# Kernel tuning notes

Hardware: AMD Instinct MI355X
Metric: run time of the kernel (lower is better)

The kernel has to match this reference:

```python
"""Bidirectional hybrid encoder trunk: 2 layers of a Griffin-style parallel-branch block.

Each layer: RMSNorm -> ONE combined input projection whose columns are split among
  (A) grouped-query attention (8 q heads / 2 kv heads, head_dim 64) with per-head RMS-normalised
      q/k and 2-D axial rotary positions, bidirectional, swept in 128-query blocks;
  (B) 2-D neighbourhood attention (8 heads, head_dim 64) over the GRID_W-wide token grid with a
      min(8, ROWS) x 16 clamped window, keys/values gathered per grid row, learned 2-D relative bias;
  plus a SiLU gate path per branch (Mamba-style widening) and one sigmoid merge gate per branch.
Each branch is projected to D_MODEL, the branches are merged by per-channel sigmoid gates and a
single output projection is added to the residual stream. 16 learned meta tokens are prepended
before layer 0 and dropped after the final RMSNorm.

Inputs:  x (BATCH, SEQ, D_MODEL) float32 and per-layer parameters stacked on a leading DEPTH axis.
Output:  (BATCH, SEQ, D_MODEL).
"""
import jax, jax.numpy as jnp
from jax import lax

D_MODEL = 1024
BATCH = 8
SEQ = 4096
DEPTH = 2

GRID_W = 64
N_META = 16
HEAD_DIM = 64
ATTN_HEADS = 8
ATTN_KV_HEADS = 2
ATTN_GROUP = ATTN_HEADS // ATTN_KV_HEADS
ATTN_WIDTH = ATTN_HEADS * HEAD_DIM
ATTN_KV_WIDTH = ATTN_KV_HEADS * HEAD_DIM
NA_HEADS = 8
NA_WIDTH = NA_HEADS * HEAD_DIM
NA_KH_MAX = 8
NA_KW = 16
Q_BLOCK = 128
ROPE_THETA = 10000.0
EPS = 1e-6
IN_SPLITS = (ATTN_WIDTH, ATTN_KV_WIDTH, ATTN_KV_WIDTH, ATTN_WIDTH,
             NA_WIDTH, NA_WIDTH, NA_WIDTH, NA_WIDTH, D_MODEL, D_MODEL)
IN_COLS = ATTN_WIDTH * 2 + ATTN_KV_WIDTH * 2 + NA_WIDTH * 4 + D_MODEL * 2


def rms_norm(x, g):
    xf = x.astype(jnp.float32)
    y = xf * lax.rsqrt(jnp.mean(xf * xf, axis=-1, keepdims=True) + EPS)
    return (y * g.astype(jnp.float32)).astype(x.dtype)


def split_cols(p):
    outs, off = [], 0
    for w in IN_SPLITS:
        outs.append(p[..., off:off + w])
        off += w
    return outs


def axial_rope_tables(n_real):
    """cos/sin (L, HEAD_DIM): dims [0:32] rotate by grid row, [32:64] by grid column.
    Meta tokens sit at axial position (0, 0)."""
    t = jnp.arange(n_real, dtype=jnp.int32)
    zeros = jnp.zeros((N_META,), jnp.int32)
    row = jnp.concatenate([zeros, t // GRID_W]).astype(jnp.float32)
    col = jnp.concatenate([zeros, t % GRID_W]).astype(jnp.float32)
    axis_dim = HEAD_DIM // 2
    inv = ROPE_THETA ** (-jnp.arange(0, axis_dim, 2, dtype=jnp.float32) / axis_dim)
    ang_r = row[:, None] * inv[None]
    ang_c = col[:, None] * inv[None]
    ang = jnp.concatenate([ang_r, ang_r, ang_c, ang_c], axis=-1)
    return jnp.cos(ang), jnp.sin(ang)


def apply_axial_rope(x, cos, sin):
    axis_dim = HEAD_DIM // 2
    q4 = axis_dim // 2
    xf = x.astype(jnp.float32)
    xr, xc = xf[..., :axis_dim], xf[..., axis_dim:]
    rot = jnp.concatenate([-xr[..., q4:], xr[..., :q4], -xc[..., q4:], xc[..., :q4]], axis=-1)
    return (xf * cos[None, :, None, :] + rot * sin[None, :, None, :]).astype(x.dtype)


def gqa_attention(q, k, v):
    """q (B,L,H,hd), k/v (B,L,KV,hd); bidirectional; meta queries form their own leading block."""
    b, l = q.shape[:2]
    n = l - N_META
    scale = HEAD_DIM ** -0.5

    def attend(qb):
        s = jnp.einsum('bqkgd,bskd->bkgqs', qb, k).astype(jnp.float32) * scale
        p = jax.nn.softmax(s, axis=-1).astype(v.dtype)
        return jnp.einsum('bkgqs,bskd->bqkgd', p, v)

    qg = q.reshape(b, l, ATTN_KV_HEADS, ATTN_GROUP, HEAD_DIM)
    o_meta = attend(qg[:, :N_META])
    q_blocks = qg[:, N_META:].reshape(b, n // Q_BLOCK, Q_BLOCK, ATTN_KV_HEADS, ATTN_GROUP, HEAD_DIM)
    q_blocks = q_blocks.transpose(1, 0, 2, 3, 4, 5)
    o_real = lax.map(attend, q_blocks).transpose(1, 0, 2, 3, 4, 5)
    o_real = o_real.reshape(b, n, ATTN_KV_HEADS, ATTN_GROUP, HEAD_DIM)
    return jnp.concatenate([o_meta, o_real], axis=1).reshape(b, l, ATTN_WIDTH)


def neighbourhood_attention(q, k, v, rpb):
    """q/k/v (B,L,H,hd); rpb (H, 2*NA_KH_MAX-1, 2*NA_KW-1).
    Grid queries: clamped kh x NA_KW window of grid neighbours (+ relative bias) plus the meta keys.
    Meta queries: meta keys only."""
    b, l = q.shape[:2]
    n = l - N_META
    rows = n // GRID_W
    kh = min(NA_KH_MAX, rows)
    scale = HEAD_DIM ** -0.5
    qm, km, vm = q[:, :N_META], k[:, :N_META], v[:, :N_META]

    s_mm = jnp.einsum('bqhd,bmhd->bhqm', qm, km).astype(jnp.float32) * scale
    o_meta = jnp.einsum('bhqm,bmhd->bqhd', jax.nn.softmax(s_mm, axis=-1).astype(v.dtype), vm)

    qg = q[:, N_META:].reshape(b, rows, GRID_W, NA_HEADS, HEAD_DIM)
    kg = k[:, N_META:].reshape(b, rows, GRID_W, NA_HEADS, HEAD_DIM)
    vg = v[:, N_META:].reshape(b, rows, GRID_W, NA_HEADS, HEAD_DIM)

    r = jnp.arange(rows)
    row_start = jnp.clip(r - kh // 2, 0, rows - kh)
    row_bias_idx = row_start[:, None] + jnp.arange(kh)[None] - r[:, None] + NA_KH_MAX - 1
    c = jnp.arange(GRID_W)
    col_start = jnp.clip(c - NA_KW // 2, 0, GRID_W - NA_KW)
    col_idx = col_start[:, None] + jnp.arange(NA_KW)[None]
    col_bias_idx = col_idx - c[:, None] + NA_KW - 1
    rpb_cols = rpb[:, :, col_bias_idx]

    def row_step(args):
        q_row, rs, rbi = args
        k_band = lax.dynamic_slice_in_dim(kg, rs, kh, axis=1)
        v_band = lax.dynamic_slice_in_dim(vg, rs, kh, axis=1)
        k_win = k_band[:, :, col_idx]
        v_win = v_band[:, :, col_idx]
        s_win = jnp.einsum('bchd,bicjhd->bhcij', q_row, k_win).astype(jnp.float32) * scale
        bias = rpb_cols[:, rbi].transpose(0, 2, 1, 3)
        s_win = s_win + bias[None].astype(jnp.float32)
        s_meta = jnp.einsum('bchd,bmhd->bhcm', q_row, km).astype(jnp.float32) * scale
        s = jnp.concatenate([s_win.reshape(b, NA_HEADS, GRID_W, kh * NA_KW), s_meta], axis=-1)
        p = jax.nn.softmax(s, axis=-1).astype(v.dtype)
        p_win = p[..., :kh * NA_KW].reshape(b, NA_HEADS, GRID_W, kh, NA_KW)
        p_meta = p[..., kh * NA_KW:]
        return (jnp.einsum('bhcij,bicjhd->bchd', p_win, v_win)
                + jnp.einsum('bhcm,bmhd->bchd', p_meta, vm))

    o_rows = lax.map(row_step, (qg.transpose(1, 0, 2, 3, 4), row_start, row_bias_idx))
    o_real = o_rows.transpose(1, 0, 2, 3, 4).reshape(b, n, NA_WIDTH)
    return jnp.concatenate([o_meta.reshape(b, N_META, NA_WIDTH), o_real], axis=1)


def hybrid_layer(x, norm_g, w_in, q_norm_g, k_norm_g, rpb, w_o_attn, w_o_na, w_out, cos, sin):
    b, l, _ = x.shape
    h = rms_norm(x, norm_g)
    proj = jnp.einsum('bld,de->ble', h, w_in)
    qa, ka, va, za, qb, kb, vb, zb, ga, gb = split_cols(proj)

    qa = apply_axial_rope(rms_norm(qa.reshape(b, l, ATTN_HEADS, HEAD_DIM), q_norm_g), cos, sin)
    ka = apply_axial_rope(rms_norm(ka.reshape(b, l, ATTN_KV_HEADS, HEAD_DIM), k_norm_g), cos, sin)
    va = va.reshape(b, l, ATTN_KV_HEADS, HEAD_DIM)
    oa = gqa_attention(qa, ka, va) * jax.nn.silu(za)

    qb = qb.reshape(b, l, NA_HEADS, HEAD_DIM)
    kb = kb.reshape(b, l, NA_HEADS, HEAD_DIM)
    vb = vb.reshape(b, l, NA_HEADS, HEAD_DIM)
    ob = neighbourhood_attention(qb, kb, vb, rpb) * jax.nn.silu(zb)

    ya = jnp.einsum('ble,ed->bld', oa, w_o_attn)
    yb = jnp.einsum('ble,ed->bld', ob, w_o_na)
    mixed = jax.nn.sigmoid(ga) * ya + jax.nn.sigmoid(gb) * yb
    return x + jnp.einsum('bld,de->ble', mixed, w_out)


def setup_inputs(seed: int = 0) -> dict:
    key = jax.random.key(seed)
    ks = jax.random.split(key, 12)
    f32 = jnp.float32
    x = jax.random.normal(ks[0], (BATCH, SEQ, D_MODEL), f32)
    meta_tokens = jax.random.normal(ks[1], (N_META, D_MODEL), f32)
    norm_g = 1.0 + 0.05 * jax.random.normal(ks[2], (DEPTH, D_MODEL), f32)
    w_in = jax.random.normal(ks[3], (DEPTH, D_MODEL, IN_COLS), f32) * D_MODEL ** -0.5
    q_norm_g = 1.0 + 0.05 * jax.random.normal(ks[4], (DEPTH, HEAD_DIM), f32)
    k_norm_g = 1.0 + 0.05 * jax.random.normal(ks[5], (DEPTH, HEAD_DIM), f32)
    na_rpb = 0.1 * jax.random.normal(ks[6], (DEPTH, NA_HEADS, 2 * NA_KH_MAX - 1, 2 * NA_KW - 1), f32)
    w_o_attn = jax.random.normal(ks[7], (DEPTH, ATTN_WIDTH, D_MODEL), f32) * ATTN_WIDTH ** -0.5
    w_o_na = jax.random.normal(ks[8], (DEPTH, NA_WIDTH, D_MODEL), f32) * NA_WIDTH ** -0.5
    w_out = jax.random.normal(ks[9], (DEPTH, D_MODEL, D_MODEL), f32) * D_MODEL ** -0.5
    final_norm_g = 1.0 + 0.05 * jax.random.normal(ks[10], (D_MODEL,), f32)
    return {"x": x, "meta_tokens": meta_tokens, "norm_g": norm_g, "w_in": w_in,
            "q_norm_g": q_norm_g, "k_norm_g": k_norm_g, "na_rpb": na_rpb,
            "w_o_attn": w_o_attn, "w_o_na": w_o_na, "w_out": w_out,
            "final_norm_g": final_norm_g}


def reference(x, meta_tokens, norm_g, w_in, q_norm_g, k_norm_g, na_rpb, w_o_attn, w_o_na, w_out, final_norm_g):
    b, s, _ = x.shape
    meta = jnp.broadcast_to(meta_tokens[None].astype(x.dtype), (b, N_META, D_MODEL))
    h = jnp.concatenate([meta, x], axis=1)
    cos, sin = axial_rope_tables(s)
    for i in range(DEPTH):
        h = hybrid_layer(h, norm_g[i], w_in[i], q_norm_g[i], k_norm_g[i], na_rpb[i],
                         w_o_attn[i], w_o_na[i], w_out[i], cos, sin)
    h = rms_norm(h, final_norm_g)
    return h[:, N_META:]
```

## Files before the change

### kernel.hip

```cpp
#include <hip/hip_runtime.h>
#include <cstdio>
#include <cstdint>
#include <cmath>

typedef unsigned short bf16_t;
typedef short bf16x8 __attribute__((ext_vector_type(8)));
typedef float f32x4 __attribute__((ext_vector_type(4)));
typedef unsigned u32x4 __attribute__((ext_vector_type(4)));
typedef unsigned u32x2 __attribute__((ext_vector_type(2)));

constexpr int DM = 1024, NB = 8, SEQ = 4096, NMETA = 16;
constexpr int NREAL = NB * SEQ;
constexpr int NTOK = NREAL + NB * NMETA;
constexpr int MPAD = 33024;
constexpr int INC = 5376;
constexpr int KVROWS = 4160;
constexpr float EPS = 1e-6f;
constexpr float LOG2E = 1.4426950408889634f;
constexpr float C2 = 0.125f * LOG2E;
constexpr int C_QA = 0, C_KA = 512, C_VA = 640, C_ZA = 768, C_QB = 1280, C_KB = 1792, C_VB = 2304, C_ZB = 2816, C_GA = 3328, C_GB = 4352;

constexpr size_t MiB = 1u << 20;
constexpr size_t WS_CTL = 0, WS_ROPE = 1 * MiB, WS_HM = 3 * MiB;
constexpr size_t WS_WIN_N = 4 * MiB, WS_WIN_P = 25 * MiB, WS_WOA = 46 * MiB, WS_WOB = 48 * MiB, WS_WOUT = 50 * MiB, WS_WOC = 54 * MiB, WS_WOUT_P = 58 * MiB;
// ... 631 lines not shown
  kf[4]=*(const __attribute__((address_space(3))) bf16x8*)(kp+4096); kf[5]=*(const __attribute__((address_space(3))) bf16x8*)(kp+4608);
  kf[6]=*(const __attribute__((address_space(3))) bf16x8*)(kp+6144); kf[7]=*(const __attribute__((address_space(3))) bf16x8*)(kp+6656);
}
__device__ __forceinline__ void kload2(bf16x8*kf,lds_cptr kp,int j){ kf[2*j]=*(const __attribute__((address_space(3))) bf16x8*)(kp+j*2048); kf[2*j+1]=*(const __attribute__((address_space(3))) bf16x8*)(kp+j*2048+512); }
__device__ __forceinline__ s16x4 vtr(lds_cptr p){ return __builtin_bit_cast(s16x4,__builtin_amdgcn_ds_read_tr16_b64_v4i16((__attribute__((address_space(3))) v4i16_t*)p)); }
__device__ __forceinline__ float rowmax(const f32x16&p0,const f32x16&p1){
  float a=max3f(p0[0],p0[1],p1[0]),b=max3f(p0[2],p0[3],p1[1]);a=max3f(a,p1[2],p1[3]);
  #pragma unroll
  for(int r=4;r<16;r+=4){a=max3f(a,p0[r],p0[r+1]);b=max3f(b,p0[r+2],p0[r+3]);a=max3f(a,p1[r],p1[r+1]);b=max3f(b,p1[r+2],p1[r+3]);}
  const float m=max2f(a,b);
  auto rr=__builtin_amdgcn_permlane32_swap(__float_as_uint(m),__float_as_uint(m),false,false);
  return max2f(__uint_as_float(rr[0]),__uint_as_float(rr[1]));
}
__device__ __forceinline__ void pv(f32x16*o,int vb,bf16x8 pa0,bf16x8 pa1,bf16x8 pa2,bf16x8 pa3){
  #pragma unroll
  for(int d0=0;d0<2;++d0){s16x4 lo[4],hi[4];
    #pragma unroll
    for(int ks=0;ks<4;++ks){
      asm volatile("ds_read_b64_tr_b16 %0,%1 offset:%c2":"=&v"(lo[ks]):"v"(vb),"i"(d0*4096+ks*1024):"memory");
      asm volatile("ds_read_b64_tr_b16 %0,%1 offset:%c2":"=&v"(hi[ks]):"v"(vb),"i"(d0*4096+ks*1024+512):"memory");}
    asm volatile("s_waitcnt lgkmcnt(0)":::"memory");SBAR();
    #define PK(k) (bf16x8){lo[k][0],lo[k][1],lo[k][2],lo[k][3],hi[k][0],hi[k][1],hi[k][2],hi[k][3]}
    o[d0]=__builtin_amdgcn_mfma_f32_32x32x16_bf16(pa0,PK(0),o[d0],0,0,0);
    o[d0]=__builtin_amdgcn_mfma_f32_32x32x16_bf16(pa1,PK(1),o[d0],0,0,0);
    o[d0]=__builtin_amdgcn_mfma_f32_32x32x16_bf16(pa2,PK(2),o[d0],0,0,0);
    o[d0]=__builtin_amdgcn_mfma_f32_32x32x16_bf16(pa3,PK(3),o[d0],0,0,0);
    #undef PK
  }
}

#ifndef ATTN_STORE16
#define ATTN_STORE16(p,v) (*(u32x4*)(p)=(v))
#endif
struct AttnPtrs { const bf16* Q; const bf16* K; const bf16* V; bf16* Z; const float* rpb; };
template<int THRL,int KIND,int NT> __device__ __forceinline__ void attn_unit(int b,int h,int blk,bool meta,const AttnPtrs&P,char*shm){
  int tid_=threadIdx.x; asm volatile("":"+v"(tid_));
  const int tid=tid_,lane=tid&63,r32=lane&31,hi=lane>>5; const int wid=__builtin_amdgcn_readfirstlane(tid>>6);
  const int wsrc=(KIND==0&&meta)?(wid&1):wid;
  int tok0,hrow0; const int NHK=(KIND==2)?8:2;
  if(KIND==2){ tok0=b*4096+(4*blk+(wid>>1))*64+(wid&1)*32; hrow0=h; }
  else if(!meta){ tok0=b*4096+blk*256+wid*32; hrow0=h; }
  else { tok0=NREAL+b*16; hrow0=4*h+2*wsrc; }
  const bool mrows=(KIND==0&&meta);
  #define ROW_TOK(row) (mrows?tok0+((row)&15):tok0+(row))
  #define ROW_HEAD(row) (mrows?hrow0+((row)>>4):hrow0)
  const int kvh=(KIND==2)?h:(meta?h:(h>>2));
  const bf16*Kh=P.K+(size_t)(b*NHK+kvh)*KVROWS*KVP,*Vh=P.V+(size_t)(b*NHK+kvh)*KVROWS*KVP;
  const int gy0=4*blk, gmin=(KIND==2)?min(max(gy0-4,0),53):0;
  const int qrw=gy0+(wid>>1), rsw=min(max(qrw-4,0),56);
  const int qc=(wid&1)*32+r32, csl=min(max(qc-8,0),48);
  const unsigned lds0=(unsigned)(uintptr_t)shm;
  float*wsf=(float*)(shm+LDS_WS)+wid*64;
  const bf16*ksrc=Kh+(long)lane*KVP+wid*8;
  const bf16*vsrc=Vh+(long)(16*(wid&3)+(lane>>2))*KVP+(wid>>2)*32+(lane&3)*8;
  const unsigned kdst=lds0+LDS_K+wid*1024, vdst=lds0+LDS_V+wid*1024;
  #define TROW(t) ((KIND==2)?(((t)==0)?0:KVBLK*(gmin+(t))):KVBLK*(t))
  #define DMA_K(t,slot) glds16(ksrc+(long)TROW(t)*KVP,(unsigned)__builtin_amdgcn_readfirstlane(kdst+(slot)))
  #define DMA_V(t,slot) glds16(vsrc+(long)TROW(t)*KVP,(unsigned)__builtin_amdgcn_readfirstlane(vdst+(slot)))
  const int vb0=(int)(lds0+LDS_V)+((lane>>4)&1)*32+(lane&3)*8+(4*hi+((lane&15)>>2))*64;
  const char*Kbase=shm+LDS_K; bf16x8 kf[8];
  const lds_cptr shm3=(lds_cptr)shm; const lds_cptr kp0=shm3+LDS_K+hi*1024+r32*16; const lds_cptr vp0=shm3+LDS_V+((lane>>4)&1)*32+(lane&3)*8+(4*hi+((lane&15)>>2))*64;
  DMA_K(0,0);DMA_V(0,0);DMA_K(1,SLOTB);
  bf16x8 qr[4];
  #pragma unroll
  for(int d0=0;d0<4;++d0)qr[d0]=*reinterpret_cast<const bf16x8*>(P.Q+(size_t)ROW_TOK(r32)*512+ROW_HEAD(r32)*64+d0*16+hi*8);
  float mhat=0.f,l_reg=0.f;f32x16 o[2];o[0]=f32x16{};o[1]=f32x16{};f32x16 negm=f32x16{};asm volatile("":"+v"(negm));
  typedef __attribute__((address_space(3))) float lds_f32;
// ... 77 lines not shown
  }
  #define DRAIN(PX0,PX1,SLOT) do{ float sacc=PX0[0]+PX0[1]; _Pragma("unroll") for(int r=2;r<16;++r)sacc+=PX0[r]; _Pragma("unroll") for(int r=0;r<16;++r)sacc+=PX1[r]; l_reg+=sacc; \
    pw0=(u32x4){PKW(PX0,0),PKW(PX0,2),PKW(PX0,4),PKW(PX0,6)};pw1=(u32x4){PKW(PX0,8),PKW(PX0,10),PKW(PX0,12),PKW(PX0,14)};pw2=(u32x4){PKW(PX1,0),PKW(PX1,2),PKW(PX1,4),PKW(PX1,6)};pw3=(u32x4){PKW(PX1,8),PKW(PX1,10),PKW(PX1,12),PKW(PX1,14)}; \
    SBAR(); pv(o,vb0+(SLOT),PAF(0),PAF(1),PAF(2),PAF(3)); }while(0)
  if constexpr((NT&1)==0){ STEP(pB0,pB1,pA0,pA1,NT-1,false,false,false); RESC(); DRAIN(pB0,pB1,sl_cur); }
  else { DRAIN(pA0,pA1,sl_prev); }
  #undef DRAIN
  #undef PKW
  #undef PAF
  #undef VFR
  #undef PIN
  #undef MX3
  #undef GAPA
  #undef GAPB
  #undef EX
  #undef VRD
  #undef KRD
  #undef STEP
  #undef ENDW
  {auto rr=__builtin_amdgcn_permlane32_swap(__float_as_uint(l_reg),__float_as_uint(l_reg),false,false);l_reg=__uint_as_float(rr[0])+__uint_as_float(rr[1]);}
  if(hi==0)wsf[32+r32]=l_reg;asm volatile("s_waitcnt lgkmcnt(0)":::"memory");
  float rli[16];
  #pragma unroll
  for(int r=0;r<16;++r)rli[r]=__builtin_amdgcn_rcpf(wsf[32+crow(r,hi)]);
  { bf16*stg=(bf16*)(shm+LDS_OST)+wid*2048;
    #pragma unroll
    for(int r=0;r<16;++r){const int orow=crow(r,hi);
      #pragma unroll
      for(int d0=0;d0<2;++d0)stg[orow*64+d0*32+r32]=__float2bfloat16(o[d0][r]*rli[r]);}
    asm volatile("s_waitcnt lgkmcnt(0)":::"memory");
    const bool dostore=!(KIND==0&&meta)||wid<2;
    #pragma unroll
    for(int i=0;i<4;++i){const int row=i*8+(lane>>3),ch=lane&7; const u32x4 v=*(const u32x4*)(stg+row*64+ch*8);
      bf16*zp=P.Z+(size_t)ROW_TOK(row)*1024+ROW_HEAD(row)*64+ch*8; const u32x4 z=*(const u32x4*)zp; u32x4 w;
      #pragma unroll
      for(int q=0;q<4;++q) w[q]=cvtpk_s(__uint_as_float(v[q]<<16)*__uint_as_float(z[q]<<16),__uint_as_float(v[q]&0xffff0000u)*__uint_as_float(z[q]&0xffff0000u));
      if(dostore)*(u32x4*)zp=w; } }
  asm volatile("s_waitcnt lgkmcnt(0)\n\ts_barrier":::"memory");
  #undef DMA_K
  #undef DMA_V
  #undef TROW
  #undef ROW_TOK
  #undef ROW_HEAD
  #undef CMASK
  #undef START
  #undef RESC
  #undef ROT
}
constexpr int ATTN_LDS_BYTES=LDS_BYTES;
#undef SBAR
#undef WAIT_BAR
}

#define GAS __attribute__((address_space(1)))
#define LAS __attribute__((address_space(3)))
typedef GAS unsigned gu32;
#define RLX_AGENT __ATOMIC_RELAXED, __HIP_MEMORY_SCOPE_AGENT
#define LDS_WAIT() asm volatile("s_waitcnt lgkmcnt(0)" ::: "memory")
#define VM_WAIT() asm volatile("s_waitcnt vmcnt(0)" ::: "memory")
#define XB_TMO      128
#define XB_XCNT(j)  (256  + 64 * (j))
#define XB_XSUB(j)  (1280 + 64 * (j))
#define XB_XGEN(j)  (2304 + 64 * (j))
#define XB_TOP      3328
#define XB_TOPGEN   3392
#define XCD_BAR_WORDS 3456
#define XB_SPIN_CAP (1u << 18)

__device__ __forceinline__ unsigned xb_ld(unsigned* p)              { return __hip_atomic_load(p, __ATOMIC_RELAXED, __HIP_MEMORY_SCOPE_AGENT); }
__device__ __forceinline__ unsigned xb_add(unsigned* p, unsigned v) { return __hip_atomic_fetch_add(p, v, __ATOMIC_RELAXED, __HIP_MEMORY_SCOPE_AGENT); }
// ... 32 lines not shown
        unsigned* bar = b.bar;
        __builtin_amdgcn_s_waitcnt(0);
        unsigned nloc = b.st[0], nx = b.st[1];
        if (nloc == 0u) { xcd_barrier_complete(bar, b.x, nloc, nx); b.st[0] = nloc; b.st[1] = nx; }
        const unsigned old = xb_add(&bar[XB_XSUB(b.x)], 1u);
        const unsigned gen = old / nloc;
        if (old + 1u == (gen + 1u) * nloc) {
            __builtin_amdgcn_fence(__ATOMIC_RELEASE, "agent");
            asm volatile("s_waitcnt vmcnt(0)" ::: "memory");
            const unsigned og = xb_add(&bar[XB_TOP], 1u);
            const unsigned tg = og / nx;
            if (og + 1u == (tg + 1u) * nx) xb_add(&bar[XB_TOPGEN], 1u);
            else XB_SPIN(xb_ld(&bar[XB_TOPGEN]) == tg, bar);
            __builtin_amdgcn_fence(__ATOMIC_ACQUIRE, "agent");
            xb_add(&bar[XB_XGEN(b.x)], 1u);
            asm volatile("s_waitcnt vmcnt(0)" ::: "memory");
        } else {
            XB_SPIN(xb_ld(&bar[XB_XGEN(b.x)]) == gen, bar);
            __builtin_amdgcn_fence(__ATOMIC_ACQUIRE, "agent");
            asm volatile("s_waitcnt vmcnt(0)" ::: "memory");
        }
    }
    __syncthreads();
}

constexpr int NWAVES = 8;
constexpr int RING_BYTES = 131072, LDSCTL_OFF = RING_BYTES, MISC_OFF = LDSCTL_OFF + 320, LDS_BYTES = 147456;
constexpr int CW_BAR = 4096;
constexpr size_t CTL_ZERO_BYTES = 1 * MiB;
constexpr int N_PHASES = 10;
static_assert(attn_body::ATTN_LDS_BYTES <= RING_BYTES, "attention scratch fits the ring region");
static_assert((CW_BAR + N_PHASES * XCD_BAR_WORDS) * 4 <= (int)CTL_ZERO_BYTES, "barrier words inside the memset block");

struct MkArgs { const float* in[11]; float* out; unsigned char* ws; int ph_lo, ph_hi, li, pad; };

__device__ __forceinline__ int head_slot(int cw) { const int wc = cw >> 6, d = cw & 63; return 128 * ((d >> 4) & 1) + 32 * wc + 16 * ((d >> 2) & 1) + 8 * (d >> 5) + 4 * ((d >> 3) & 1) + (d & 3); }
__device__ __forceinline__ int elem_slot(int cw) { const int e = cw & 31; return (cw & ~31) + 16 * ((e >> 2) & 1) + 4 * (e >> 3) + (e & 3); }
__device__ __forceinline__ int in_slot(int ncol) { const int t = ncol >> 8, cw = ncol & 255; const bool head = (t < 3) || (t >= 5 && t < 11); return t * 256 + (head ? head_slot(cw) : elem_slot(cw)); }

template <bool INMAP> __device__ __forceinline__ void p0_transpose_item(const float* W, int K, int N, bf16_t* WT, int ldk, int koff, LAS float* scr, int item, int lane) {
    const int nblk = N / 32, kb = item / nblk, nb = item % nblk, k0 = 64 * kb, n0 = 32 * nb;
#pragma unroll 8
    for (int i = 0; i < 32; ++i) { const int kk = 2 * i + (lane >> 5); scr[kk * 33 + (lane & 31)] = W[(size_t)(k0 + kk) * N + n0 + (lane & 31)]; }
    LDS_WAIT(); asm volatile("" ::: "memory");
    const int c = lane & 7;
#pragma unroll
    for (int j = 0; j < 4; ++j) { const int n = (lane >> 3) + 8 * j; const LAS float* s = scr + (8 * c) * 33 + n;
        u32x4 o; o.x = pk2(s[0 * 33], s[1 * 33]); o.y = pk2(s[2 * 33], s[3 * 33]); o.z = pk2(s[4 * 33], s[5 * 33]); o.w = pk2(s[6 * 33], s[7 * 33]);
        const int nc = n0 + n, row = INMAP ? in_slot(nc) : ((nc & ~255) + elem_slot(nc & 255));
        *(u32x4*)(WT + (size_t)row * ldk + koff + k0 + 8 * c) = o; }
    LDS_WAIT(); asm volatile("" ::: "memory");
}

struct Ptrs {
    const float *x, *meta, *norm_g, *w_in, *qng, *kng, *rpb, *w_oa, *w_ob, *w_out, *fin_g; float* out;
    float *rope, *HM, *rowp; bf16_t *WinP, *WoC, *WoutP, *XN, *QA, *QB, *MIX, *Z, *KA, *VA, *KB, *VB, *GA, *GB;
};
__device__ __forceinline__ void p0_prologue(const Ptrs& P, LAS unsigned char* lds, int vcu, int G, int wave, int lane) {
    LAS float* scr = (LAS float*)(lds + wave * 16384);
    const int gw = vcu * NWAVES + wave, NGW = G * NWAVES;
    constexpr int I_IN = (DM / 64) * (INC / 32), I_O = (512 / 64) * (DM / 32), I_OUT = (DM / 64) * (DM / 32), I_L = I_IN + 2 * I_O + I_OUT;
    for (int it = gw; it < 2 * I_L; it += NGW) {
        const int l = it / I_L; int r = it % I_L;
        if (r < I_IN) { p0_transpose_item<true>(P.w_in + (size_t)l * DM * INC, DM, INC, P.WinP + (size_t)l * INC * DM, DM, 0, scr, r, lane); continue; } r -= I_IN;
        if (r < I_O) { p0_transpose_item<false>(P.w_oa + (size_t)l * 512 * DM, 512, DM, P.WoC + (size_t)l * DM * DM, DM, 0, scr, r, lane); continue; } r -= I_O;
        if (r < I_O) { p0_transpose_item<false>(P.w_ob + (size_t)l * 512 * DM, 512, DM, P.WoC + (size_t)l * DM * DM, DM, 512, scr, r, lane); continue; } r -= I_O;
// ... 19 lines not shown

__device__ __forceinline__ void na_meta_wave(int b, int h, const Ptrs& P, int lane) {
    const int q = lane & 15, dq = lane >> 4, tok = NREAL + b * 16 + q;
    float qv[16], o[16], s[16];
    { const bf16_t* qp = P.QB + (size_t)tok * 512 + h * 64 + 16 * dq;
#pragma unroll
      for (int c = 0; c < 2; ++c) { const u32x4 v = *(const u32x4*)(qp + 8 * c);
#pragma unroll
        for (int e = 0; e < 4; ++e) { qv[8 * c + 2 * e] = bf2f(v[e] & 0xffff); qv[8 * c + 2 * e + 1] = bf2f(v[e] >> 16); } } }
    const bf16_t* Kh = P.KB + (size_t)(b * 8 + h) * KVROWS * 64 + 16 * dq; const bf16_t* Vh = P.VB + (size_t)(b * 8 + h) * KVROWS * 64 + 16 * dq;
    float mx = -INFINITY;
#pragma unroll
    for (int j = 0; j < 16; ++j) { float acc = 0.f;
#pragma unroll
        for (int c = 0; c < 2; ++c) { const u32x4 v = *(const u32x4*)(Kh + j * 64 + 8 * c);
#pragma unroll
            for (int e = 0; e < 4; ++e) acc += qv[8 * c + 2 * e] * bf2f(v[e] & 0xffff) + qv[8 * c + 2 * e + 1] * bf2f(v[e] >> 16); }
        acc += __shfl_xor(acc, 16); acc += __shfl_xor(acc, 32); s[j] = acc; mx = fmaxf(mx, acc); }
    float l = 0.f;
#pragma unroll
    for (int i = 0; i < 16; ++i) o[i] = 0.f;
#pragma unroll
    for (int j = 0; j < 16; ++j) { const float p = exp2f(s[j] - mx); l += p;
#pragma unroll
        for (int c = 0; c < 2; ++c) { const u32x4 v = *(const u32x4*)(Vh + j * 64 + 8 * c);
#pragma unroll
            for (int e = 0; e < 4; ++e) { o[8 * c + 2 * e] += p * bf2f(v[e] & 0xffff); o[8 * c + 2 * e + 1] += p * bf2f(v[e] >> 16); } } }
    const float inv = 1.f / l; bf16_t* zp = P.Z + (size_t)tok * 1024 + 512 + h * 64 + 16 * dq;
#pragma unroll
    for (int c = 0; c < 2; ++c) { const u32x4 z = *(const u32x4*)(zp + 8 * c); u32x4 w;
#pragma unroll
        for (int e = 0; e < 4; ++e) w[e] = pk2(o[8 * c + 2 * e] * inv * bf2f(z[e] & 0xffff), o[8 * c + 2 * e + 1] * inv * bf2f(z[e] >> 16));
        *(u32x4*)(zp + 8 * c) = w; }
}

typedef const __attribute__((address_space(4))) MkArgs* KArgP;
__device__ __forceinline__ KArgP kargs() { KArgP p = (KArgP)__builtin_amdgcn_kernarg_segment_ptr(); asm volatile("" : "+s"(p)); return p; }
__device__ __forceinline__ Ptrs make_ptrs() {
    KArgP a = kargs(); Ptrs P; unsigned char* ws = a->ws;
    P.x = a->in[0]; P.meta = a->in[1]; P.norm_g = a->in[2]; P.w_in = a->in[3]; P.qng = a->in[4]; P.kng = a->in[5]; P.rpb = a->in[6];
    P.w_oa = a->in[7]; P.w_ob = a->in[8]; P.w_out = a->in[9]; P.fin_g = a->in[10]; P.out = a->out;
    P.rope = (float*)(ws + WS_ROPE); P.HM = (float*)(ws + WS_HM); P.rowp = (float*)(ws + WS_ROWP);
    P.WinP = (bf16_t*)(ws + WS_WIN_P); P.WoC = (bf16_t*)(ws + WS_WOC); P.WoutP = (bf16_t*)(ws + WS_WOUT_P); P.XN = (bf16_t*)(ws + WS_XN);
    P.QA = (bf16_t*)(ws + WS_QA); P.QB = (bf16_t*)(ws + WS_QB); P.MIX = (bf16_t*)(ws + WS_MIX); P.Z = (bf16_t*)(ws + WS_Z);
    P.KA = (bf16_t*)(ws + WS_KA); P.VA = (bf16_t*)(ws + WS_VA); P.KB = (bf16_t*)(ws + WS_KB); P.VB = (bf16_t*)(ws + WS_VB); P.GA = (bf16_t*)(ws + WS_GA); P.GB = (bf16_t*)(ws + WS_GB);
    return P;
}
__global__ void __launch_bounds__(NWAVES * 64, 2) mk_fwd(MkArgs args) {
    extern __shared__ __attribute__((aligned(16))) unsigned char lds[];
    LAS unsigned char* L = (LAS unsigned char*)lds;
    volatile LAS unsigned* MISC = (volatile LAS unsigned*)(L + MISC_OFF);
    const int tid = threadIdx.x;
    const int G = gridDim.x; const int bx = blockIdx.x;
    const int vcu_ = (G % 8 == 0) ? (bx % 8) * (G / 8) + bx / 8 : bx;
#define VCU vcu_
#define WAVE (__builtin_amdgcn_readfirstlane((int)threadIdx.x >> 6))
#define LANE ([]() __attribute__((always_inline)) { int t_ = threadIdx.x; asm volatile("" : "+v"(t_)); return t_ & 63; }())
    for (int u = tid; u < (LDS_BYTES - LDSCTL_OFF) / 4; u += NWAVES * 64) ((LAS unsigned*)(L + LDSCTL_OFF))[u] = 0u;
    __syncthreads();
    XcdBarrier bar = xcd_barrier_post((unsigned*)(args.ws + WS_CTL) + CW_BAR + args.li * XCD_BAR_WORDS, MISC + 8);
    const int lo = args.ph_lo, hi = args.ph_hi;
#define IN(k) (lo <= (k) && (k) < hi)
#define SEAM(k) do { if (IN(k) && IN((k) + 1)) xcd_barrier(bar); } while (0)

    if (IN(0)) { const Ptrs P = make_ptrs(); p0_prologue(P, L, VCU, G, WAVE, LANE); SEAM(0); }

#pragma unroll 1
    for (int l = 0; l < 2; ++l) {
        const int pb = 1 + 4 * l;
        if (IN(pb)) {
            const Ptrs P = make_ptrs();
            pg8::Gemm g{P.XN, P.WinP + (size_t)l * INC * DM, MPAD, INC, DM}; pg8::StaticOrder S; S.init(MPAD, INC, G, bx);
            pg8::EpiIn E{P.rowp + (size_t)l * MPAD * 16, P.qng + l * 64, P.kng + l * 64, P.rope, P.QA, P.KA, P.VA, P.Z, P.QB, P.KB, P.VB, P.GA, P.GB};
            pg8::gemm_phase<pg8::EpiIn, pg8::StaticOrder, true, true>(L, g, S, E);
            SEAM(pb);
        }
        if (IN(pb + 1)) {
            { const Ptrs P = make_ptrs(); const int vcu = VCU;
              const attn_body::AttnPtrs PA{(const attn_body::bf16*)P.QA, (const attn_body::bf16*)P.KA, (const attn_body::bf16*)P.VA, (attn_body::bf16*)P.Z, nullptr};
              const int nun = (l == 0 && vcu < 16) ? 5 : 4;
#pragma unroll 1
              for (int i = 0; i < nun; ++i) {
                const bool meta = i == 4; const int pair = meta ? vcu : (vcu >> 4), qb = vcu & 15;
                attn_body::attn_unit<8, 0, 65>(pair >> 1, meta ? (pair & 1) : 4 * (pair & 1) + i, qb, meta, PA, (char*)lds);
              } }
            { const Ptrs P = make_ptrs(); const int vcu = VCU;
              const attn_body::AttnPtrs PB{(const attn_body::bf16*)P.QB, (const attn_body::bf16*)P.KB, (const attn_body::bf16*)P.VB, (attn_body::bf16*)(P.Z + 512), P.rpb + (size_t)l * 8 * 465};
#pragma unroll 1
              for (int u = vcu; u < 1024; u += G) {
                const int bh = (u & 255) >> 2, blk = 4 * (u & 3) + (u >> 8);
                attn_body::attn_unit<8, 2, 12>(bh >> 3, bh & 7, blk, false, PB, (char*)lds);
              }
              if (l == 0) { const int ln = LANE; for (int u = vcu * NWAVES + WAVE; u < 64; u += G * NWAVES) na_meta_wave(u >> 3, u & 7, P, ln); } }
            SEAM(pb + 1);
        }
        if (IN(pb + 2)) {
            const Ptrs P = make_ptrs();
            pg8::Gemm g{P.Z, P.WoC + (size_t)l * DM * DM, MPAD, DM, DM}; pg8::StaticOrder S; S.init(MPAD, DM, G, bx);
            pg8::EpiMix E{P.GA, P.GB, P.MIX};
            pg8::gemm_phase<pg8::EpiMix, pg8::StaticOrder, true, true>(L, g, S, E);
            SEAM(pb + 2);
        }
        if (IN(pb + 3)) {
            const Ptrs P = make_ptrs();
            pg8::Gemm g{P.MIX, P.WoutP + (size_t)l * DM * DM, MPAD, DM, DM}; pg8::StaticOrder S; S.init(MPAD, DM, G, bx);
            pg8::EpiOut E;
            if (l == 0) E = pg8::EpiOut{P.x, P.meta, 1, P.out, P.HM, P.norm_g + DM, P.XN, P.rowp + (size_t)1 * MPAD * 16};
            else E = pg8::EpiOut{P.out, P.HM, 0, P.out, nullptr, nullptr, nullptr, P.rowp + (size_t)2 * MPAD * 16};
            pg8::gemm_phase<pg8::EpiOut, pg8::StaticOrder, true, true>(L, g, S, E);
            SEAM(pb + 3);
        }
    }
    if (IN(9)) {
        const Ptrs P = make_ptrs(); const int lane = LANE;
        const float* rp = P.rowp + (size_t)2 * MPAD * 16;
        for (int r = VCU * NWAVES + WAVE; r < NREAL; r += G * NWAVES) {
            const float rstd = pg8::rowp_rstd(rp, r); float* p = P.out + (size_t)r * DM;
#pragma unroll
            for (int j = 0; j < 4; ++j) { const f32x4 v = *(const f32x4*)(p + 256 * j + 4 * lane), gg = *(const f32x4*)(P.fin_g + 256 * j + 4 * lane); *(f32x4*)(p + 256 * j + 4 * lane) = v * rstd * gg; }
        }
    }
#undef IN
#undef SEAM
#undef VCU
#undef WAVE
#undef LANE
}

#ifndef OPT_MASK
#define OPT_MASK 0x3FF
#endif
#ifndef FORCE_HYBRID
#define FORCE_HYBRID 0
#endif
extern "C" void kernel_launch(void* const* d_in, const int* in_sizes, int n_in, void* d_out, int out_size, void* d_ws, size_t ws_size, hipStream_t stream) {
    static int grid = 0;
    if (grid == 0) {
        if (n_in != 11 || ws_size < WS_END || out_size != NREAL * DM) { fprintf(stderr, "kernel_launch: unexpected shapes (n_in %d, ws %zu, out %d)\n", n_in, ws_size, out_size); grid = -1; return; }
        int dev = 0, cus = 0, per_cu = 0;
        if (hipGetDevice(&dev) != hipSuccess || hipDeviceGetAttribute(&cus, hipDeviceAttributeMultiprocessorCount, dev) != hipSuccess) { grid = -1; return; }
        if (hipFuncSetAttribute((const void*)mk_fwd, hipFuncAttributeMaxDynamicSharedMemorySize, LDS_BYTES) != hipSuccess) { fprintf(stderr, "kernel_launch: hipFuncSetAttribute failed\n"); grid = -1; return; }
        if (hipOccupancyMaxActiveBlocksPerMultiprocessor(&per_cu, (const void*)mk_fwd, NWAVES * 64, LDS_BYTES) != hipSuccess || per_cu < 1) { fprintf(stderr, "kernel_launch: occupancy query says %d blocks per CU\n", per_cu); (void)hipGetLastError(); }
        grid = cus;
    }
    if (grid < 0) return;
    const float* x = (const float*)d_in[0]; const float* meta = (const float*)d_in[1]; const float* norm_g = (const float*)d_in[2]; const float* w_in = (const float*)d_in[3];
    const float* qng = (const float*)d_in[4]; const float* kng = (const float*)d_in[5]; const float* rpb = (const float*)d_in[6];
    const float* w_oa = (const float*)d_in[7]; const float* w_ob = (const float*)d_in[8]; const float* w_out = (const float*)d_in[9]; const float* fin_g = (const float*)d_in[10];
    unsigned char* ws = (unsigned char*)d_ws; float* out = (float*)d_out;
    (void)hipMemsetAsync(ws + WS_CTL, 0, CTL_ZERO_BYTES, stream);
    MkArgs a{};
    for (int i = 0; i < 11; ++i) a.in[i] = (const float*)d_in[i];
    a.out = out; a.ws = ws;
    if (OPT_MASK == 0x3FF && !FORCE_HYBRID) {
        a.ph_lo = 0; a.ph_hi = N_PHASES; a.li = 0;
        hipLaunchKernelGGL(mk_fwd, dim3(grid), dim3(NWAVES * 64), LDS_BYTES, stream, a);
        return;
    }
    float* rowp = (float*)(ws + WS_ROWP); float* rope = (float*)(ws + WS_ROPE); float* HM = (float*)(ws + WS_HM);
    bf16_t* WinN = (bf16_t*)(ws + WS_WIN_N); bf16_t* WoA = (bf16_t*)(ws + WS_WOA); bf16_t* WoB = (bf16_t*)(ws + WS_WOB); bf16_t* Wout = (bf16_t*)(ws + WS_WOUT);
    bf16_t* XN = (bf16_t*)(ws + WS_XN); bf16_t* QA = (bf16_t*)(ws + WS_QA); bf16_t* QB = (bf16_t*)(ws + WS_QB); bf16_t* MIX = (bf16_t*)(ws + WS_MIX); bf16_t* Z = (bf16_t*)(ws + WS_Z);
    bf16_t* KA = (bf16_t*)(ws + WS_KA); bf16_t* VA = (bf16_t*)(ws + WS_VA); bf16_t* KB = (bf16_t*)(ws + WS_KB); bf16_t* VB = (bf16_t*)(ws + WS_VB); bf16_t* GA = (bf16_t*)(ws + WS_GA); bf16_t* GB = (bf16_t*)(ws + WS_GB);
    auto mk = [&](int p) { a.ph_lo = p; a.ph_hi = p + 1; a.li = p; hipLaunchKernelGGL(mk_fwd, dim3(grid), dim3(NWAVES * 64), LDS_BYTES, stream, a); };
    for (int l = 0; l < 2; ++l) {
        k_transpose<<<dim3(INC / 32, DM / 32), 256, 0, stream>>>(w_in + (size_t)l * DM * INC, WinN + (size_t)l * INC * DM, DM, INC);
        k_transpose<<<dim3(DM / 32, 512 / 32), 256, 0, stream>>>(w_oa + (size_t)l * 512 * DM, WoA + (size_t)l * DM * 512, 512, DM);
        k_transpose<<<dim3(DM / 32, 512 / 32), 256, 0, stream>>>(w_ob + (size_t)l * 512 * DM, WoB + (size_t)l * DM * 512, 512, DM);
        k_transpose<<<dim3(DM / 32, DM / 32), 256, 0, stream>>>(w_out + (size_t)l * DM * DM, Wout + (size_t)l * DM * DM, DM, DM);
    }
    if (OPT_MASK != 0) mk(0);
    if (!(OPT_MASK & 1)) { k_misc<<<256, 256, 0, stream>>>(rope, KA, VA, KB, VB, XN, Z, rowp); k_rownorm<<<NTOK / 4, 256, 0, stream>>>(x, meta, 1, norm_g, XN, rowp); }
    for (int l = 0; l < 2; ++l) {
        const int pb = 1 + 4 * l;
        if ((OPT_MASK >> pb) & 1) mk(pb);
        else { InArgs ia{XN, WinN + (size_t)l * INC * DM, rowp + (size_t)l * MPAD * 16, qng + l * 64, kng + l * 64, rope, QA, KA, VA, Z, QB, KB, VB, GA, GB}; k_inproj_naive<<<dim3(INC / 64, MPAD / 64), 256, 0, stream>>>(ia); }
        if ((OPT_MASK >> (pb + 1)) & 1) mk(pb + 1);
// ... 10 lines not shown
```

Baseline: 2.323 ms.

## Split meta-token rows into skinny MFMA path and rebalance attention work per CU

For layer 0, the meta-token rows of the mix and output projections move into dedicated skinny MFMA routines run by a subset of CUs, so the main GEMMs cover only NREAL rows instead of the padded row count. The neighbourhood-attention loop switches from a strided sweep to a fixed per-CU unit schedule that balances work against the extra meta attention units. The grid is pinned to 256 CUs. A PROBE_DUP macro, default off, can re-run phases for timing, and the attention output pointer is split from its input for that purpose. The cost is extra skinny-path code, and the launch now fails on devices with fewer than 256 CUs.

New measurement: 2.143 ms. 7.8% less time.

```diff
diff --git a/kernel.hip b/kernel.hip
--- a/kernel.hip
+++ b/kernel.hip
@@ -687,7 +687,7 @@
 #ifndef ATTN_STORE16
 #define ATTN_STORE16(p,v) (*(u32x4*)(p)=(v))
 #endif
-struct AttnPtrs { const bf16* Q; const bf16* K; const bf16* V; bf16* Z; const float* rpb; };
+struct AttnPtrs { const bf16* Q; const bf16* K; const bf16* V; const bf16* Z; bf16* Zo; const float* rpb; };
 template<int THRL,int KIND,int NT> __device__ __forceinline__ void attn_unit(int b,int h,int blk,bool meta,const AttnPtrs&P,char*shm){
   int tid_=threadIdx.x; asm volatile("":"+v"(tid_));
   const int tid=tid_,lane=tid&63,r32=lane&31,hi=lane>>5; const int wid=__builtin_amdgcn_readfirstlane(tid>>6);
@@ -831,10 +831,10 @@
     const bool dostore=!(KIND==0&&meta)||wid<2;
     #pragma unroll
     for(int i=0;i<4;++i){const int row=i*8+(lane>>3),ch=lane&7; const u32x4 v=*(const u32x4*)(stg+row*64+ch*8);
-      bf16*zp=P.Z+(size_t)ROW_TOK(row)*1024+ROW_HEAD(row)*64+ch*8; const u32x4 z=*(const u32x4*)zp; u32x4 w;
+      const size_t zo_=(size_t)ROW_TOK(row)*1024+ROW_HEAD(row)*64+ch*8; const u32x4 z=*(const u32x4*)(P.Z+zo_); u32x4 w;
       #pragma unroll
       for(int q=0;q<4;++q) w[q]=cvtpk_s(__uint_as_float(v[q]<<16)*__uint_as_float(z[q]<<16),__uint_as_float(v[q]&0xffff0000u)*__uint_as_float(z[q]&0xffff0000u));
-      if(dostore)*(u32x4*)zp=w; } }
+      if(dostore)*(u32x4*)(P.Zo+zo_)=w; } }
   asm volatile("s_waitcnt lgkmcnt(0)\n\ts_barrier":::"memory");
   #undef DMA_K
   #undef DMA_V
@@ -933,6 +933,9 @@
 static_assert(attn_body::ATTN_LDS_BYTES <= RING_BYTES, "attention scratch fits the ring region");
 static_assert((CW_BAR + N_PHASES * XCD_BAR_WORDS) * 4 <= (int)CTL_ZERO_BYTES, "barrier words inside the memset block");
 
+#ifndef PROBE_DUP
+#define PROBE_DUP 0
+#endif
 struct MkArgs { const float* in[11]; float* out; unsigned char* ws; int ph_lo, ph_hi, li, pad; };
 
 __device__ __forceinline__ int head_slot(int cw) { const int wc = cw >> 6, d = cw & 63; return 128 * ((d >> 4) & 1) + 32 * wc + 16 * ((d >> 2) & 1) + 8 * (d >> 5) + 4 * ((d >> 3) & 1) + (d & 3); }
@@ -1018,6 +1021,46 @@
 #pragma unroll
         for (int e = 0; e < 4; ++e) w[e] = pk2(o[8 * c + 2 * e] * inv * bf2f(z[e] & 0xffff), o[8 * c + 2 * e + 1] * inv * bf2f(z[e] >> 16));
         *(u32x4*)(zp + 8 * c) = w; }
+}
+
+__device__ __forceinline__ f32x4 skinny_acc(const bf16_t* __restrict__ A, const bf16_t* __restrict__ B, int K) {
+    f32x4 acc = {0.f, 0.f, 0.f, 0.f};
+#pragma unroll 1
+    for (int k0 = 0; k0 < K; k0 += 256) {
+        bf16x8 a[8], b[8];
+#pragma unroll
+        for (int i = 0; i < 8; ++i) { a[i] = *(const bf16x8*)(A + k0 + 32 * i); b[i] = *(const bf16x8*)(B + k0 + 32 * i); }
+#pragma unroll
+        for (int i = 0; i < 8; ++i) acc = __builtin_amdgcn_mfma_f32_16x16x32_bf16(b[i], a[i], acc, 0, 0, 0);
+    }
+    return acc;
+}
+__device__ __forceinline__ void skinny_mix(const Ptrs& P, int vcu, int wave, int lane) {
+    if (vcu >= 128 || wave >= 4) return;
+    const int fr = lane & 15, fq = lane >> 4, r = NREAL + 16 * (vcu >> 4) + fr, c0 = 64 * (vcu & 15) + 16 * wave, c = c0 + fr;
+    const bf16_t* Ar = P.Z + (size_t)r * 1024 + 8 * fq; const bf16_t* Br = P.WoC + (size_t)((c & ~255) + elem_slot(c & 255)) * 1024 + 8 * fq;
+    const f32x4 a1 = skinny_acc(Ar, Br, 512), a2 = skinny_acc(Ar + 512, Br + 512, 512);
+    const size_t off = (size_t)r * 1024 + c0 + 4 * fq;
+    const u32x2 ga = *(const u32x2*)(P.GA + off), gb = *(const u32x2*)(P.GB + off);
+    u32x2 o; o.x = pk2(bf2f(ga.x & 0xffff) * a1[0] + bf2f(gb.x & 0xffff) * a2[0], bf2f(ga.x >> 16) * a1[1] + bf2f(gb.x >> 16) * a2[1]);
+    o.y = pk2(bf2f(ga.y & 0xffff) * a1[2] + bf2f(gb.y & 0xffff) * a2[2], bf2f(ga.y >> 16) * a1[3] + bf2f(gb.y >> 16) * a2[3]);
+    *(u32x2*)(P.MIX + off) = o;
+}
+__device__ __forceinline__ void skinny_out(const Ptrs& P, int vcu, int wave, int lane, LAS float* part) {
+    if (vcu < 128 && wave < 4) {
+        const int fr = lane & 15, fq = lane >> 4, r = NREAL + 16 * (vcu >> 4) + fr, c0 = 64 * (vcu & 15) + 16 * wave, c = c0 + fr, cc = c0 + 4 * fq;
+        const bf16_t* Ar = P.MIX + (size_t)r * 1024 + 8 * fq; const bf16_t* Br = P.WoutP + (size_t)((c & ~255) + elem_slot(c & 255)) * 1024 + 8 * fq;
+        const f32x4 acc = skinny_acc(Ar, Br, 1024);
+        const f32x4 h = *(const f32x4*)(P.meta + (size_t)((r - NREAL) & 15) * DM + cc) + acc;
+        *(f32x4*)(P.HM + (size_t)(r - NREAL) * DM + cc) = h;
+        const f32x4 g = *(const f32x4*)(P.norm_g + DM + cc);
+        u32x2 o; o.x = pk2(h[0] * g[0], h[1] * g[1]); o.y = pk2(h[2] * g[2], h[3] * g[3]); *(u32x2*)(P.XN + (size_t)r * DM + cc) = o;
+        float ss = (h[0] * h[0] + h[1] * h[1]) + (h[2] * h[2] + h[3] * h[3]); ss += __shfl_xor(ss, 16); ss += __shfl_xor(ss, 32);
+        if (fq == 0) part[wave * 16 + fr] = ss;
+    }
+    __syncthreads();
+    if (vcu < 128 && wave == 0 && lane < 16) P.rowp[((size_t)MPAD + NREAL + 16 * (vcu >> 4) + lane) * 16 + (vcu & 15)] = (part[lane] + part[16 + lane]) + (part[32 + lane] + part[48 + lane]);
+    __syncthreads();
 }
 
 typedef const __attribute__((address_space(4))) MkArgs* KArgP;
@@ -1058,22 +1101,29 @@
             const Ptrs P = make_ptrs();
             pg8::Gemm g{P.XN, P.WinP + (size_t)l * INC * DM, MPAD, INC, DM}; pg8::StaticOrder S; S.init(MPAD, INC, G, bx);
             pg8::EpiIn E{P.rowp + (size_t)l * MPAD * 16, P.qng + l * 64, P.kng + l * 64, P.rope, P.QA, P.KA, P.VA, P.Z, P.QB, P.KB, P.VB, P.GA, P.GB};
-            pg8::gemm_phase<pg8::EpiIn, pg8::StaticOrder, true, true>(L, g, S, E);
+#pragma unroll 1
+            for (int rep = ((PROBE_DUP & 1) && l == 0) ? 0 : 1; rep < 2; ++rep) { if (rep == 0) { int z_ = 0; asm volatile("" : "+s"(z_)); } pg8::gemm_phase<pg8::EpiIn, pg8::StaticOrder, true, true>(L, g, S, E); if (rep == 0) xcd_barrier(bar); }
             SEAM(pb);
         }
         if (IN(pb + 1)) {
             { const Ptrs P = make_ptrs(); const int vcu = VCU;
-              const attn_body::AttnPtrs PA{(const attn_body::bf16*)P.QA, (const attn_body::bf16*)P.KA, (const attn_body::bf16*)P.VA, (attn_body::bf16*)P.Z, nullptr};
+              attn_body::AttnPtrs PA{(const attn_body::bf16*)P.QA, (const attn_body::bf16*)P.KA, (const attn_body::bf16*)P.VA, (const attn_body::bf16*)P.Z, (attn_body::bf16*)P.Z, nullptr};
               const int nun = (l == 0 && vcu < 16) ? 5 : 4;
+              const int ndup = ((PROBE_DUP & 2) && l == 1) ? 4 : 0;
 #pragma unroll 1
-              for (int i = 0; i < nun; ++i) {
+              for (int ii = 0; ii < nun + ndup; ++ii) {
+                const int i = ii < ndup ? ii : ii - ndup; PA.Zo = (attn_body::bf16*)(ii < ndup ? P.XN : P.Z);
                 const bool meta = i == 4; const int pair = meta ? vcu : (vcu >> 4), qb = vcu & 15;
                 attn_body::attn_unit<8, 0, 65>(pair >> 1, meta ? (pair & 1) : 4 * (pair & 1) + i, qb, meta, PA, (char*)lds);
               } }
             { const Ptrs P = make_ptrs(); const int vcu = VCU;
-              const attn_body::AttnPtrs PB{(const attn_body::bf16*)P.QB, (const attn_body::bf16*)P.KB, (const attn_body::bf16*)P.VB, (attn_body::bf16*)(P.Z + 512), P.rpb + (size_t)l * 8 * 465};
+              attn_body::AttnPtrs PB{(const attn_body::bf16*)P.QB, (const attn_body::bf16*)P.KB, (const attn_body::bf16*)P.VB, (const attn_body::bf16*)(P.Z + 512), (attn_body::bf16*)(P.Z + 512), P.rpb + (size_t)l * 8 * 465};
+              const int ndupb = ((PROBE_DUP & 4) && l == 1) ? 4 : 0;
+              const int nb = (l == 0) ? (vcu < 16 ? 2 : (vcu < 48 ? 5 : 4)) : 4;
 #pragma unroll 1
-              for (int u = vcu; u < 1024; u += G) {
+              for (int ii = 0; ii < nb + ndupb; ++ii) {
+                const int i2 = ii < ndupb ? ii : ii - ndupb; PB.Zo = (attn_body::bf16*)(ii < ndupb ? P.XN + 512 : P.Z + 512);
+                const int u = (i2 < 4) ? vcu + 256 * i2 : ((vcu - 16) >> 1) + 256 * (2 + ((vcu - 16) & 1));
                 const int bh = (u & 255) >> 2, blk = 4 * (u & 3) + (u >> 8);
                 attn_body::attn_unit<8, 2, 12>(bh >> 3, bh & 7, blk, false, PB, (char*)lds);
               }
@@ -1082,18 +1132,22 @@
         }
         if (IN(pb + 2)) {
             const Ptrs P = make_ptrs();
-            pg8::Gemm g{P.Z, P.WoC + (size_t)l * DM * DM, MPAD, DM, DM}; pg8::StaticOrder S; S.init(MPAD, DM, G, bx);
+            if (l == 0) skinny_mix(P, VCU, WAVE, LANE);
+            pg8::Gemm g{P.Z, P.WoC + (size_t)l * DM * DM, NREAL, DM, DM}; pg8::StaticOrder S; S.init(NREAL, DM, G, bx);
             pg8::EpiMix E{P.GA, P.GB, P.MIX};
-            pg8::gemm_phase<pg8::EpiMix, pg8::StaticOrder, true, true>(L, g, S, E);
+#pragma unroll 1
+            for (int rep = ((PROBE_DUP & 8) && l == 0) ? 0 : 1; rep < 2; ++rep) { if (rep == 0) { int z_ = 0; asm volatile("" : "+s"(z_)); } pg8::gemm_phase<pg8::EpiMix, pg8::StaticOrder, true, true>(L, g, S, E); if (rep == 0) xcd_barrier(bar); }
             SEAM(pb + 2);
         }
         if (IN(pb + 3)) {
             const Ptrs P = make_ptrs();
-            pg8::Gemm g{P.MIX, P.WoutP + (size_t)l * DM * DM, MPAD, DM, DM}; pg8::StaticOrder S; S.init(MPAD, DM, G, bx);
+            if (l == 0) skinny_out(P, VCU, WAVE, LANE, (LAS float*)(L + LDSCTL_OFF));
+            pg8::Gemm g{P.MIX, P.WoutP + (size_t)l * DM * DM, NREAL, DM, DM}; pg8::StaticOrder S; S.init(NREAL, DM, G, bx);
             pg8::EpiOut E;
             if (l == 0) E = pg8::EpiOut{P.x, P.meta, 1, P.out, P.HM, P.norm_g + DM, P.XN, P.rowp + (size_t)1 * MPAD * 16};
             else E = pg8::EpiOut{P.out, P.HM, 0, P.out, nullptr, nullptr, nullptr, P.rowp + (size_t)2 * MPAD * 16};
-            pg8::gemm_phase<pg8::EpiOut, pg8::StaticOrder, true, true>(L, g, S, E);
+#pragma unroll 1
+            for (int rep = ((PROBE_DUP & 8) && l == 0) ? 0 : 1; rep < 2; ++rep) { if (rep == 0) { int z_ = 0; asm volatile("" : "+s"(z_)); } pg8::gemm_phase<pg8::EpiOut, pg8::StaticOrder, true, true>(L, g, S, E); if (rep == 0) xcd_barrier(bar); }
             SEAM(pb + 3);
         }
     }
@@ -1127,7 +1181,8 @@
         if (hipGetDevice(&dev) != hipSuccess || hipDeviceGetAttribute(&cus, hipDeviceAttributeMultiprocessorCount, dev) != hipSuccess) { grid = -1; return; }
         if (hipFuncSetAttribute((const void*)mk_fwd, hipFuncAttributeMaxDynamicSharedMemorySize, LDS_BYTES) != hipSuccess) { fprintf(stderr, "kernel_launch: hipFuncSetAttribute failed\n"); grid = -1; return; }
         if (hipOccupancyMaxActiveBlocksPerMultiprocessor(&per_cu, (const void*)mk_fwd, NWAVES * 64, LDS_BYTES) != hipSuccess || per_cu < 1) { fprintf(stderr, "kernel_launch: occupancy query says %d blocks per CU\n", per_cu); (void)hipGetLastError(); }
-        grid = cus;
+        if (cus < 256) { fprintf(stderr, "kernel_launch: %d CUs, need 256\n", cus); grid = -1; return; }
+        grid = 256;
     }
     if (grid < 0) return;
     const float* x = (const float*)d_in[0]; const float* meta = (const float*)d_in[1]; const float* norm_g = (const float*)d_in[2]; const float* w_in = (const float*)d_in[3];
```
